# Optimization experiments

Measured on AMD Instinct MI355X. Metric: run time of the kernel, lower is better.

Reference implementation:

```python
import jax
import jax.numpy as jnp
from jax import lax

D_MODEL = 1024
BATCH = 32
SEQ = 2048
DEC_BATCH = 32
DEC_SEQ = 32
PAST_LEN = 4096

CHUNK = 64
N_META = 16
Q_BLOCK = 128
EPS = 1e-6
NEG = -1e30
MLA_HEADS = 8
QK_NOPE = 64
QK_ROPE = 32
V_DIM = 64
Q_LORA = 256
KV_LORA = 128
ROPE_BASE = 10000.0
ATTN_SCALE = (QK_NOPE + QK_ROPE) ** -0.5
MLA_DIM = MLA_HEADS * V_DIM
MLA_COLS = Q_LORA + KV_LORA + QK_ROPE
RWKV_HEADS = 8
RWKV_HEAD = 64
RWKV_DIM = RWKV_HEADS * RWKV_HEAD
DECAY_LORA = 64
AAA_LORA = 64
GATE_LORA = 128
LNX_EPS = 64e-5
RWKV_COLS = 3 * RWKV_DIM + DECAY_LORA + AAA_LORA + GATE_LORA
IN_COLS = MLA_COLS + RWKV_COLS
MIX_DIM = MLA_DIM + RWKV_DIM
D_FF = -(-8 * D_MODEL // (3 * 256)) * 256


def rmsnorm(x, g, eps=EPS):
    xf = x.astype(jnp.float32)
    y = xf * lax.rsqrt(jnp.mean(xf * xf, axis=-1, keepdims=True) + eps)
    return (y * g.astype(jnp.float32)).astype(x.dtype)


def rope(x, pos):
    half = x.shape[-1] // 2
    inv = ROPE_BASE ** (-jnp.arange(half, dtype=jnp.float32) / half)
    ang = pos.astype(jnp.float32)[:, None] * inv[None, :]
    shape = (ang.shape[0],) + (1,) * (x.ndim - 3) + (half,)
    cos = jnp.cos(ang).reshape(shape).astype(x.dtype)
    sin = jnp.sin(ang).reshape(shape).astype(x.dtype)
    x1, x2 = x[..., :half], x[..., half:]
    return jnp.concatenate([x1 * cos - x2 * sin, x1 * sin + x2 * cos], axis=-1)


def mla_kv_rows(p_mla, pos, kv_norm_g, kn_rope_g):
    c = rmsnorm(p_mla[..., Q_LORA:Q_LORA + KV_LORA], kv_norm_g)
    kr = rope(rmsnorm(p_mla[..., Q_LORA + KV_LORA:MLA_COLS], kn_rope_g), pos)
    return c, kr


def mla_queries(p_mla, pos, q_norm_g, w_q_up, qn_nope_g, qn_rope_g):
    b, l = p_mla.shape[:2]
    ql = rmsnorm(p_mla[..., :Q_LORA], q_norm_g)
    q = (ql @ w_q_up).reshape(b, l, MLA_HEADS, QK_NOPE + QK_ROPE)
    qn = rmsnorm(q[..., :QK_NOPE], qn_nope_g)
    qr = rope(rmsnorm(q[..., QK_NOPE:], qn_rope_g), pos)
    return qn, qr


def expand_latent(c, w_kv_up, kn_nope_g):
    b, l = c.shape[:2]
    kv = (c @ w_kv_up).reshape(b, l, MLA_HEADS, QK_NOPE + V_DIM)
    return rmsnorm(kv[..., :QK_NOPE], kn_nope_g), kv[..., QK_NOPE:]


def attend_block(qn, qr, q_chunk, kn, kr, v, k_chunk):
    s = jnp.einsum('bqhd,bkhd->bhqk', qn, kn) + jnp.einsum('bqhr,bkr->bhqk', qr, kr)
    s = s.astype(jnp.float32) * ATTN_SCALE
    mask = k_chunk[None, :] <= q_chunk[:, None]
    s = jnp.where(mask[None, None], s, NEG)
    p = jax.nn.softmax(s, axis=-1).astype(v.dtype)
    return jnp.einsum('bhqk,bkhd->bqhd', p, v)


def prompt_attention(qn, qr, q_chunk, kn, kr, v, k_chunk):
    b, s = qn.shape[:2]
    nb = s // Q_BLOCK

    def blocks(t):
        return jnp.swapaxes(t.reshape((b, nb, Q_BLOCK) + t.shape[2:]), 0, 1)

    out = lax.map(lambda a: attend_block(a[0], a[1], a[2], kn, kr, v, k_chunk),
                  (blocks(qn), blocks(qr), q_chunk.reshape(nb, Q_BLOCK)))
    return jnp.swapaxes(out, 0, 1).reshape(b, s, MLA_DIM)


def heads(t):
    return t.reshape(t.shape[:-1] + (RWKV_HEADS, RWKV_HEAD))


def rwkv_inputs(p_rw, prev, mu_shift, w0, w2, a0, a2, k_k, k_a):
    shifted = jnp.concatenate([prev[:, None, :].astype(p_rw.dtype), p_rw[:, :-1]], axis=1)
    xm = p_rw + (shifted - p_rw) * mu_shift
    o = RWKV_DIM
    r, k, v = xm[..., :o], xm[..., o:2 * o], xm[..., 2 * o:3 * o]
    wl = xm[..., 3 * o:3 * o + DECAY_LORA]
    al = xm[..., 3 * o + DECAY_LORA:3 * o + DECAY_LORA + AAA_LORA]
    gl = xm[..., 3 * o + DECAY_LORA + AAA_LORA:]
    w_log = -jax.nn.softplus(-(w0 + jnp.tanh(wl) @ w2).astype(jnp.float32)) - 0.5
    decay = jnp.exp(-jnp.exp(w_log))
    a = jax.nn.sigmoid((a0 + al @ a2).astype(jnp.float32))
    kk = heads((k * k_k).astype(jnp.float32))
    kk = kk / jnp.maximum(jnp.sqrt(jnp.sum(kk * kk, axis=-1, keepdims=True)), 1e-12)
    k_eff = k.astype(jnp.float32) * (1.0 + (a - 1.0) * k_a.astype(jnp.float32))
    return (heads(r.astype(jnp.float32)), heads(decay), heads(k_eff),
            heads(v.astype(jnp.float32)), kk, heads(a), gl)


def wkv_scan(s0, r, w, k, v, kk, a):
    def step(S, inp):
        r_t, w_t, k_t, v_t, kk_t, a_t = inp
        sa = jnp.einsum('bhvk,bhk->bhv', S, -kk_t)
        S = (S * w_t[:, :, None, :] + sa[..., None] * (kk_t * a_t)[:, :, None, :]
             + v_t[..., None] * k_t[:, :, None, :])
        return S, jnp.einsum('bhvk,bhk->bhv', S, r_t)

    xs = tuple(jnp.swapaxes(t, 0, 1) for t in (r, w, k, v, kk, a))
    S, ys = lax.scan(step, s0.astype(jnp.float32), xs)
    return S, jnp.swapaxes(ys, 0, 1)


def rwkv_out(y, r, k, v, gl, g2, r_k, lnx_g, lnx_b):
    b, l = y.shape[:2]
    mean = jnp.mean(y, axis=-1, keepdims=True)
    var = jnp.mean(jnp.square(y - mean), axis=-1, keepdims=True)
    yn = ((y - mean) * lax.rsqrt(var + LNX_EPS)).reshape(b, l, RWKV_DIM)
    yn = yn * lnx_g.astype(jnp.float32) + lnx_b.astype(jnp.float32)
    bonus = (jnp.sum(r * k * r_k.astype(jnp.float32), axis=-1, keepdims=True) * v).reshape(b, l, RWKV_DIM)
    g = jax.nn.sigmoid(gl) @ g2
    return (yn + bonus).astype(gl.dtype) * g


def layer_tail(x, attn, rw, attn_out_g, w_out, norm_ffn_g, w_gate, w_up, w_down):
    mix = jnp.concatenate([rmsnorm(attn, attn_out_g), rw], axis=-1)
    h = x + mix @ w_out
    u = rmsnorm(h, norm_ffn_g)
    return h + (jax.nn.silu(u @ w_gate) * (u @ w_up)) @ w_down


def setup_inputs(seed: int = 0) -> dict:
    key = jax.random.key(seed)
    ks = jax.random.split(key, 40)

    def nrm(k, shape, scale):
        return jax.random.normal(k, shape, jnp.float32) * scale

    return {
        'x_prompt': nrm(ks[0], (BATCH, SEQ, D_MODEL), 1.0),
        'x_sample': nrm(ks[1], (DEC_BATCH, DEC_SEQ, D_MODEL), 1.0),
        'cache_kv_latent': nrm(ks[2], (DEC_BATCH, PAST_LEN, KV_LORA), 1.0),
        'cache_k_rope': nrm(ks[3], (DEC_BATCH, PAST_LEN, QK_ROPE), 1.0),
        'state_wkv': nrm(ks[4], (DEC_BATCH, RWKV_HEADS, RWKV_HEAD, RWKV_HEAD), 0.1),
        'state_shift': nrm(ks[5], (DEC_BATCH, RWKV_COLS), 1.0),
        'meta_tokens': nrm(ks[6], (N_META, D_MODEL), 1.0),
        'norm_mix_g': 1.0 + nrm(ks[7], (D_MODEL,), 0.02),
        'w_in': nrm(ks[8], (D_MODEL, IN_COLS), D_MODEL ** -0.5),
        'q_norm_g': 1.0 + nrm(ks[9], (Q_LORA,), 0.02),
        'w_q_up': nrm(ks[10], (Q_LORA, MLA_HEADS * (QK_NOPE + QK_ROPE)), Q_LORA ** -0.5),
        'kv_norm_g': 1.0 + nrm(ks[11], (KV_LORA,), 0.02),
        'w_kv_up': nrm(ks[12], (KV_LORA, MLA_HEADS * (QK_NOPE + V_DIM)), KV_LORA ** -0.5),
        'qn_nope_g': 1.0 + nrm(ks[13], (QK_NOPE,), 0.02),
        'qn_rope_g': 1.0 + nrm(ks[14], (QK_ROPE,), 0.02),
        'kn_nope_g': 1.0 + nrm(ks[15], (QK_NOPE,), 0.02),
        'kn_rope_g': 1.0 + nrm(ks[16], (QK_ROPE,), 0.02),
        'attn_out_g': 1.0 + nrm(ks[17], (MLA_DIM,), 0.02),
        'mu_shift': jax.random.uniform(ks[18], (RWKV_COLS,), jnp.float32, 0.0, 1.0),
        'w0': jax.random.uniform(ks[19], (RWKV_DIM,), jnp.float32, -6.0, -1.0),
        'w2': nrm(ks[20], (DECAY_LORA, RWKV_DIM), 0.1 * DECAY_LORA ** -0.5),
        'a0': nrm(ks[21], (RWKV_DIM,), 0.1),
        'a2': nrm(ks[22], (AAA_LORA, RWKV_DIM), 0.5 * AAA_LORA ** -0.5),
        'g2': nrm(ks[23], (GATE_LORA, RWKV_DIM), GATE_LORA ** -0.5),
        'k_k': 0.85 + nrm(ks[24], (RWKV_DIM,), 0.02),
        'k_a': 1.0 + nrm(ks[25], (RWKV_DIM,), 0.02),
        'r_k': nrm(ks[26], (RWKV_HEADS, RWKV_HEAD), 0.1),
        'lnx_g': 1.0 + nrm(ks[27], (RWKV_DIM,), 0.02),
        'lnx_b': nrm(ks[28], (RWKV_DIM,), 0.02),
        'w_out': nrm(ks[29], (MIX_DIM, D_MODEL), MIX_DIM ** -0.5),
        'norm_ffn_g': 1.0 + nrm(ks[30], (D_MODEL,), 0.02),
        'w_gate': nrm(ks[31], (D_MODEL, D_FF), D_MODEL ** -0.5),
        'w_up': nrm(ks[32], (D_MODEL, D_FF), D_MODEL ** -0.5),
        'w_down': nrm(ks[33], (D_FF, D_MODEL), D_FF ** -0.5),
    }


def reference(x_prompt, x_sample, cache_kv_latent, cache_k_rope, state_wkv, state_shift,
              meta_tokens, norm_mix_g, w_in, q_norm_g, w_q_up, kv_norm_g, w_kv_up,
              qn_nope_g, qn_rope_g, kn_nope_g, kn_rope_g, attn_out_g, mu_shift, w0, w2,
              a0, a2, g2, k_k, k_a, r_k, lnx_g, lnx_b, w_out, norm_ffn_g, w_gate, w_up, w_down):
    b, s = x_prompt.shape[:2]
    L = N_META + s
    xf = jnp.concatenate([jnp.broadcast_to(meta_tokens.astype(x_prompt.dtype)[None], (b, N_META, D_MODEL)),
                          x_prompt], axis=1)
    proj = rmsnorm(xf, norm_mix_g) @ w_in
    p_mla, p_rw = proj[..., :MLA_COLS], proj[..., MLA_COLS:]
    pos = jnp.arange(L, dtype=jnp.int32)
    k_chunk = jnp.concatenate([jnp.full((N_META,), -1, jnp.int32),
                               jnp.arange(s, dtype=jnp.int32) // CHUNK])
    q_chunk = jnp.arange(s, dtype=jnp.int32) // CHUNK
    c_p, kr_p = mla_kv_rows(p_mla, pos, kv_norm_g, kn_rope_g)
    kn_p, v_p = expand_latent(c_p, w_kv_up, kn_nope_g)
    qn_p, qr_p = mla_queries(p_mla[:, N_META:], pos[N_META:], q_norm_g, w_q_up, qn_nope_g, qn_rope_g)
    attn_p = prompt_attention(qn_p, qr_p, q_chunk, kn_p, kr_p, v_p, k_chunk)
    r, w, k, v, kk, a, gl = rwkv_inputs(p_rw, jnp.zeros((b, RWKV_COLS), p_rw.dtype),
                                        mu_shift, w0, w2, a0, a2, k_k, k_a)
    wkv_p, y_rw = wkv_scan(jnp.zeros((b, RWKV_HEADS, RWKV_HEAD, RWKV_HEAD), jnp.float32),
                           r, w, k, v, kk, a)
    rw_p = rwkv_out(y_rw[:, N_META:], r[:, N_META:], k[:, N_META:], v[:, N_META:],
                    gl[:, N_META:], g2, r_k, lnx_g, lnx_b)
    y_prompt = layer_tail(x_prompt, attn_p, rw_p, attn_out_g, w_out, norm_ffn_g, w_gate, w_up, w_down)
    shift_p = p_rw[:, -1]

    db, ds = x_sample.shape[:2]
    past = cache_kv_latent.shape[1]
    proj_s = rmsnorm(x_sample, norm_mix_g) @ w_in
    ps_mla, ps_rw = proj_s[..., :MLA_COLS], proj_s[..., MLA_COLS:]
    pos_s = past + jnp.arange(ds, dtype=jnp.int32)
    c_s, kr_s = mla_kv_rows(ps_mla, pos_s, kv_norm_g, kn_rope_g)
# ... rest of the reference not shown
```

## Files before the change

kernel.hip:

```cpp
#include <hip/hip_runtime.h>
#include <hip/hip_cooperative_groups.h>
#include <cstdio>
#include <cstdint>
namespace cg = cooperative_groups;

namespace pg8 {
#define PG8_LAS __attribute__((address_space(3)))
typedef unsigned short bf16_t;
typedef short bf16x8 __attribute__((ext_vector_type(8)));
typedef float f32x4 __attribute__((ext_vector_type(4)));
typedef unsigned u32x4 __attribute__((ext_vector_type(4)));
constexpr int BM = 256, BK = 64, HALF = 128, HTB = HALF * BK * 2  , STAGE_BYTES = 8 * HTB, NXCD = 8, WGM = 8;

__host__ __device__ __forceinline__ int lds_byte(int r, int c) { const int st = (r >> 4) * 2 + (c >> 5), rr = r & 15, cc = c & 31, ob = rr * 64 + cc * 2; return st * 1024 + (ob ^ (((ob >> 9) & 1) << 5)); }
__host__ __device__ __forceinline__ void stage_rc(int b, int& R, int& C) { const int st = b / 1024, sb = b % 1024, swz = sb ^ (((sb >> 9) & 1) << 5); R = (st >> 1) * 16 + swz / 64; C = (st & 1) * 32 + (swz % 64) / 2; }
__host__ __device__ __forceinline__ int perm32(int rho) { const int n = rho >> 4, i = rho & 15; return 8 * (i >> 2) + 4 * n + (i & 3); }

struct Unit { int pm, pn, kc; };
struct Gemm { const bf16_t* A; const bf16_t* Bt; int M, N, K, Kc, wv; };

struct StaticOrder {
    int nM, nN, nwg, G, c;
    __host__ __device__ void init(int M, int N, int G_, int c_) { nM = M / BM; nN = N / BM; nwg = nM * nN; G = G_; c = c_; }
    __host__ __device__ bool next(int i, Unit& u) const {
// ... 109 lines not shown
#pragma unroll
                    for (int n = 0; n < 2; ++n) acc[a][b][m][n] = (f32x4){0.f, 0.f, 0.f, 0.f};
        cur = nxt; cA = nA; cB = nB; ++ui;
        if constexpr (ALIGN_EPI) { if (wr == 1) PG8_BAR; }
    }
    PG8_WAIT_V(0);
    if constexpr (!ALIGN_EPI) { if (wr == 0) PG8_BAR; }
    PG8_BAR;
    if constexpr (Epi::AFTER_DRAIN) { E.fused(acc, cur, wr, wc, fr, fq, lds, wid, lane); S.done(cur); }
#undef PG8_SA
#undef PG8_SB
#undef PG8_STAGE
#undef PG8_LDA
#undef PG8_LDB
#undef PG8_MMA
#undef PG8_WAIT_V
#undef PG8_WAIT_L
#undef PG8_BAR
#undef PG8_SCHED
}
}

#define LAS __attribute__((address_space(3)))
typedef unsigned short bf16_t;
typedef float f32x4 __attribute__((ext_vector_type(4)));
typedef float f32x2 __attribute__((ext_vector_type(2)));
typedef float f32x16 __attribute__((ext_vector_type(16)));
typedef unsigned u32x4 __attribute__((ext_vector_type(4)));
typedef unsigned u32x2 __attribute__((ext_vector_type(2)));
typedef short bf16x8 __attribute__((ext_vector_type(8)));

constexpr int DM = 1024, NB = 32, SEQ = 2048, NMETA = 16, LP = 2064, DSQ = 32, PAST = 4096, KSAMP = 4128;
constexpr int MP = NB * LP;
constexpr int MS = NB * DSQ;
constexpr int M1 = MP + MS;
constexpr int M2P = NB * SEQ;
constexpr int M2 = M2P + MS;
constexpr int KPB = 2112;
constexpr int MKP = NB * KPB;
constexpr int MK = MKP + NB * KSAMP;
constexpr int NPROJ = 2304, INCOLS = 2208, RW0 = 416, RWC = 1792, DFF = 2816;
constexpr float EPS = 1e-6f, LNX_EPS = 64e-5f;
constexpr float QSCALE = 0.10206207261596577f * 1.4426950408889634f;

constexpr size_t OFF_YP = 0, OFF_YS = 67108864, OFF_KVP = 68157440, OFF_KRP = 76611584, OFF_WKVP = 78725120, OFF_SHP = 79773696,
                 OFF_KVS = 79831040, OFF_KRS = 79962112, OFF_WKVS = 79994880, OFF_SHS = 81043456;

constexpr size_t MiB = 1u << 20;
constexpr size_t WS_WIN = 0, WS_WQ = 5 * MiB, WS_WKV = 6 * MiB, WS_WL = 7 * MiB, WS_WOUT = 8 * MiB, WS_WGU = 10 * MiB, WS_WDN = 22 * MiB;
constexpr size_t WS_CTL = 28 * MiB;
constexpr size_t WS_XN = 32 * MiB, WS_PROJ = 163 * MiB;
constexpr size_t WS_CALL = 32 * MiB, WS_KRALL = 81 * MiB, WS_QL = 94 * MiB, WS_LIN = 127 * MiB;
constexpr size_t WS_RKV = 460 * MiB, WS_Q = 163 * MiB, WS_E = 262 * MiB, WS_A = 328 * MiB, WS_G = 394 * MiB;
constexpr size_t WS_MIX = 657 * MiB, WS_KN = 262 * MiB, WS_V = 457 * MiB, WS_ATT = 787 * MiB;
constexpr size_t WS_H = 32 * MiB, WS_U = 292 * MiB, WS_ACT = 422 * MiB;
constexpr size_t WS_HS = 790 * MiB;
constexpr size_t WS_PB5 = 430 * MiB, WS_PB7 = 300 * MiB;
constexpr size_t WS_NEED = 852 * MiB;
constexpr int LDS_BYTES = 139264;

struct P {
    const float *xp, *xs, *ckv, *ckr, *swkv, *sshift, *meta, *g_mix, *w_in, *g_q, *w_qup, *g_kv, *w_kvup, *g_qn, *g_qr, *g_kn, *g_kr, *g_ao,
                *mu, *w0, *w2, *a0, *a2, *g2, *k_k, *k_a, *r_k, *lnx_g, *lnx_b, *w_out, *g_ffn, *w_gate, *w_up, *w_down;
    float* out; unsigned char* ws;
};
__device__ __forceinline__ int lane_id() { int l; asm volatile("v_mbcnt_lo_u32_b32 %0, -1, 0\n\tv_mbcnt_hi_u32_b32 %0, -1, %0" : "=v"(l)); return l; }

__device__ __forceinline__ float bf2f(unsigned b) { return __uint_as_float(b << 16); }
__device__ __forceinline__ float bflo(unsigned w) { return __uint_as_float(w << 16); }
__device__ __forceinline__ float bfhi(unsigned w) { return __uint_as_float(w & 0xffff0000u); }
__device__ __forceinline__ unsigned pk2(float lo, float hi) { return pg8::cvt_pk_bf16(lo, hi); }
__device__ __forceinline__ float wave_sum(float v) {
#pragma unroll
    for (int o = 1; o < 64; o <<= 1) v += __shfl_xor(v, o);
    return v;
}
__device__ __forceinline__ float red16(float v) { v += __shfl_xor(v, 1); v += __shfl_xor(v, 2); v += __shfl_xor(v, 4); v += __shfl_xor(v, 8); return v; }
__device__ __forceinline__ float sigmoidf_(float x) { return 1.0f / (1.0f + __expf(-x)); }
__device__ __forceinline__ void rope_cs(float pos, int j, float& c, float& s) {
    const float inv = exp2f(-0.8304820237218406f * (float)j);
    const float ang = pos * inv;
    const float k = rintf(ang * 0.15915494309189535f);
    float r = fmaf(-k, 6.2831854820251465f, ang); r = fmaf(-k, -1.7484555e-7f, r);
    s = __sinf(r); c = __cosf(r);
}
__device__ __forceinline__ float row_pos(int row1) { return row1 < MP ? (float)(row1 % LP) : (float)(PAST + ((row1 - MP) & 31)); }

namespace pg8 {
struct EpiStore {
    static constexpr bool PERM = true, AFTER_DRAIN = false;
    bf16_t* O; int ldc;
    __device__ __forceinline__ void operator()(const f32x4 (&acc)[2][2][4][2], const Unit& u, int wr, int wc, int fr, int fq) const {
        const int row0 = u.pm * BM + wr * 64 + fr, col0 = u.pn * BM + wc * 32 + 8 * fq;
#pragma unroll
        for (int ai = 0; ai < 2; ++ai)
#pragma unroll
            for (int m = 0; m < 4; ++m) { bf16_t* rowp = O + (size_t)(row0 + ai * HALF + m * 16) * ldc + col0;
#pragma unroll
                for (int bj = 0; bj < 2; ++bj) { const f32x4 v0 = acc[ai][bj][m][0], v1 = acc[ai][bj][m][1]; u32x4 w;
                    w.x = cvt_pk_bf16(v0[0], v0[1]); w.y = cvt_pk_bf16(v0[2], v0[3]); w.z = cvt_pk_bf16(v1[0], v1[1]); w.w = cvt_pk_bf16(v1[2], v1[3]);
                    *(u32x4*)(rowp + bj * HALF) = w; } }
    }
};
struct EpiKV {
    static constexpr bool PERM = true, AFTER_DRAIN = false;
    bf16_t* KN; bf16_t* V; const float* gk;
    __device__ __forceinline__ void operator()(const f32x4 (&acc)[2][2][4][2], const Unit& u, int wr, int wc, int fr, int fq) const {
        const int slot = u.pn * 4 + wc, h = slot & 7;
        const size_t off0 = (size_t)(u.pm * BM + wr * 64 + fr) * 512 + h * 64 + 8 * fq;
        if (slot >= 8) {
#pragma unroll
            for (int ai = 0; ai < 2; ++ai)
// ... 351 lines not shown
__device__ __forceinline__ f32x2 hi2(f32x4 v) { return __builtin_shufflevector(v, v, 2, 3); }
__device__ __forceinline__ f32x2 fma2(f32x2 a, f32x2 b, f32x2 c) { return __builtin_elementwise_fma(a, b, c); }
__device__ __forceinline__ float sv_row(f32x2 (&S)[4], const ScanVec& s, float vi) {
    f32x2 a1 = S[0] * lo2(s.k0), a2 = S[0] * lo2(s.q0);
    a1 = fma2(S[1], hi2(s.k0), a1); a2 = fma2(S[1], hi2(s.q0), a2);
    a1 = fma2(S[2], lo2(s.k1), a1); a2 = fma2(S[2], lo2(s.q1), a2);
    a1 = fma2(S[3], hi2(s.k1), a1); a2 = fma2(S[3], hi2(s.q1), a2);
    const float d1 = red8(a1.x + a1.y), d2 = red8(a2.x + a2.y);
    const float sa = -d1;
    const float y = d2 + sa * s.sc[0] + vi * s.sc[1];
    const f32x2 sa2 = {sa, sa}, vi2 = {vi, vi};
    S[0] = fma2(S[0], lo2(s.w0), fma2(sa2, lo2(s.b0), vi2 * lo2(s.e0)));
    S[1] = fma2(S[1], hi2(s.w0), fma2(sa2, hi2(s.b0), vi2 * hi2(s.e0)));
    S[2] = fma2(S[2], lo2(s.w1), fma2(sa2, lo2(s.b1), vi2 * lo2(s.e1)));
    S[3] = fma2(S[3], hi2(s.w1), fma2(sa2, hi2(s.b1), vi2 * hi2(s.e1)));
    return y;
}
__device__ __forceinline__ void sv_step(f32x2 (&S0)[4], f32x2 (&S1)[4], const ScanVec& s, LAS float* Yc, int t, int i2, int j) {
    const float y0 = sv_row(S0, s, s.vi0), y1 = sv_row(S1, s, s.vi1);
    if (j == 0) { Yc[t * 64 + i2] = y0; Yc[t * 64 + 32 + i2] = y1; }
}
__device__ __forceinline__ void scan_stage_c(const ScanConst& C, const LAS float* buf, const LAS float* Yc, int tl, int dq, bool valid, u32x2 graw, bf16_t* dst) {
    const f32x4 y = *(const LAS f32x4*)(Yc + tl * 64 + 4 * dq);
    const float mean = red16d((y[0] + y[1]) + (y[2] + y[3])) * (1.0f / 64.0f);
    const f32x4 d = y - mean;
    const float var = red16d((d[0] * d[0] + d[1] * d[1]) + (d[2] * d[2] + d[3] * d[3])) * (1.0f / 64.0f);
    const f32x4 v = *(const LAS f32x4*)(buf + 10240 + tl * 64 + 4 * dq);
    const float bon = buf[12288 + tl * 4 + 2];
    if (valid) {
        const float rstd = rsqrtf(var + LNX_EPS);
        const f32x4 g = {bflo(graw.x), bfhi(graw.x), bflo(graw.y), bfhi(graw.y)};
        const f32x4 o = (d * rstd * C.lg + C.lb + v * bon) * g;
        u32x2 w; w.x = pk2(o[0], o[1]); w.y = pk2(o[2], o[3]);
        *(u32x2*)dst = w;
    }
}

constexpr int BG_PER_UNIT = 20480;
constexpr size_t BG_NV1 = (size_t)NB * PAST * 128 / 4;
__device__ __forceinline__ bool bg_load(const P& p, int uu, int li, f32x4& v) {
    if (uu < 0 || li >= BG_PER_UNIT) return false;
    const size_t g = (size_t)uu * BG_PER_UNIT + li;
    v = g < BG_NV1 ? *(const f32x4*)(p.ckv + g * 4) : *(const f32x4*)(p.ckr + (g - BG_NV1) * 4);
    return true;
}
__device__ __forceinline__ void bg_store(const P& p, int uu, int li, const f32x4& v) {
    const size_t g = (size_t)uu * BG_PER_UNIT + li;
    u32x2 w; w.x = pk2(v[0], v[1]); w.y = pk2(v[2], v[3]);
    if (g < BG_NV1) { const size_t idx = g * 4; const int b = (int)(idx / ((size_t)PAST * 128)); const size_t rem = idx - (size_t)b * PAST * 128;
        *(u32x2*)((bf16_t*)(p.ws + WS_CALL) + ((size_t)MKP + (size_t)b * KSAMP) * 128 + rem) = w; }
    else { const size_t idx = (g - BG_NV1) * 4; const int b = (int)(idx / ((size_t)PAST * 32)); const size_t rem = idx - (size_t)b * PAST * 32;
        *(u32x2*)((bf16_t*)(p.ws + WS_KRALL) + ((size_t)MKP + (size_t)b * KSAMP) * 32 + rem) = w; }
}

__device__ __forceinline__ void scan_unit(const P& p, int wv, LAS unsigned char* lds, int row1_base, int nsteps, const float* s0, float* s_out, int first_out, int row2_base, int h, int bg_unit) {
    const int tid_l = wv * 64 + lane_id(); const int tid = tid_l;
    const bool is_rec = tid < 256;
    LAS float* BUF = (LAS float*)lds;
    LAS float* Y = BUF + 2 * SC_BUF;
    const bf16_t* RKV = (const bf16_t*)(p.ws + WS_RKV); const bf16_t* LO = (const bf16_t*)(p.ws + WS_E);
    bf16_t* MIX = (bf16_t*)(p.ws + WS_MIX);
    const int nch = (nsteps + 31) >> 5;
    __syncthreads();
    if (is_rec) {
        const int i2 = tid >> 3, j = tid & 7;
        f32x2 S0[4], S1[4];
        if (s0) { const f32x4 a = *(const f32x4*)(s0 + i2 * 64 + 8 * j), b = *(const f32x4*)(s0 + i2 * 64 + 8 * j + 4), c = *(const f32x4*)(s0 + (i2 + 32) * 64 + 8 * j), d = *(const f32x4*)(s0 + (i2 + 32) * 64 + 8 * j + 4);
            S0[0] = lo2(a); S0[1] = hi2(a); S0[2] = lo2(b); S0[3] = hi2(b); S1[0] = lo2(c); S1[1] = hi2(c); S1[2] = lo2(d); S1[3] = hi2(d); }
        else {
#pragma unroll
            for (int cc = 0; cc < 4; ++cc) { S0[cc] = (f32x2){0.f, 0.f}; S1[cc] = (f32x2){0.f, 0.f}; } }
        const unsigned lbase = (unsigned)(unsigned long long)BUF;
        __syncthreads();
        for (int c = 0; c < nch; ++c) {
            const int c0 = c * 32, T = (nsteps - c0) < 32 ? (nsteps - c0) : 32;
            LAS float* Yc = Y + (c & 1) * 2048;
            const unsigned bb = lbase + (unsigned)(c & 1) * (SC_BUF * 4u);
            unsigned a_vec = bb + 32u * j, a_sc = bb, a_v = bb + 4u * i2;
            ScanVec va, vb;
            sv_issue(va, a_vec, a_sc, a_v); sv_wait(va);
            for (int t = 0; t < T; t += 2) {
                sv_issue(vb, a_vec + 256u, a_sc + 16u, a_v + 256u);
                sv_step(S0, S1, va, Yc, t, i2, j);
                sv_wait(vb);
                const unsigned adv = (t + 2 < T) ? 2u : 1u;
                a_vec += 256u * adv; a_sc += 16u * adv; a_v += 256u * adv;
                sv_issue(va, a_vec, a_sc, a_v);
                sv_step(S0, S1, vb, Yc, t + 1, i2, j);
                sv_wait(va);
            }
            __syncthreads();
        }
        float* so = s_out + i2 * 64 + 8 * j;
        *(f32x4*)so = (f32x4){S0[0].x, S0[0].y, S0[1].x, S0[1].y}; *(f32x4*)(so + 4) = (f32x4){S0[2].x, S0[2].y, S0[3].x, S0[3].y};
        *(f32x4*)(so + 2048) = (f32x4){S1[0].x, S1[0].y, S1[1].x, S1[1].y}; *(f32x4*)(so + 2052) = (f32x4){S1[2].x, S1[2].y, S1[3].x, S1[3].y};
    } else {
        const int ptid = tid - 256, tt = ptid >> 4, dq = ptid & 15, hc = h * 64 + 4 * dq;
        ScanConst C;
        C.kk = *(const f32x4*)(p.k_k + hc); C.ka = *(const f32x4*)(p.k_a + hc); C.rk = *(const f32x4*)(p.r_k + hc);
        C.lg = *(const f32x4*)(p.lnx_g + hc); C.lb = *(const f32x4*)(p.lnx_b + hc); C.w0 = *(const f32x4*)(p.w0 + hc); C.a0 = *(const f32x4*)(p.a0 + hc);
        ScanPre pa, pb; ScanKeep kdummy;
        pa.r = pa.k = pa.v = pa.lw = pa.la = pa.g = (u32x2){0u, 0u}; pb = pa;
        if (tt < nsteps) scan_load(pa, RKV, LO, (size_t)(row1_base + tt), hc);
        if (tt + 16 < nsteps) scan_load(pb, RKV, LO, (size_t)(row1_base + tt + 16), hc);
        if (tt < nsteps) scan_stage_a(pa, C, BUF, tt, dq, kdummy);
        if (tt + 16 < nsteps) scan_stage_a(pb, C, BUF, tt + 16, dq, kdummy);
        if (32 + tt < nsteps) scan_load(pa, RKV, LO, (size_t)(row1_base + 32 + tt), hc);
        if (48 + tt < nsteps) scan_load(pb, RKV, LO, (size_t)(row1_base + 48 + tt), hc);
        __syncthreads();
        for (int c = 0; c < nch; ++c) {
            const int c0 = c * 32;
            f32x4 bg0, bg1; const int bgl0 = (2 * c) * 256 + ptid, bgl1 = (2 * c + 1) * 256 + ptid;
            const bool hb0 = bg_load(p, bg_unit, bgl0, bg0), hb1 = bg_load(p, bg_unit, bgl1, bg1);
            if (c >= 1) {
                const int pc0 = c0 - 32; const LAS float* bufp = BUF + ((c - 1) & 1) * SC_BUF; const LAS float* Yp = Y + ((c - 1) & 1) * 2048;
                const int tok0 = pc0 + tt, tok1 = pc0 + tt + 16;
                const bool v0 = tok0 >= first_out, v1 = tok1 >= first_out;
                u32x2 g0 = {0u, 0u}, g1 = {0u, 0u};
                if (v0) g0 = *(const u32x2*)(LO + (size_t)(row1_base + tok0) * 1536 + 1024 + hc);
                if (v1) g1 = *(const u32x2*)(LO + (size_t)(row1_base + tok1) * 1536 + 1024 + hc);
                scan_stage_c(C, bufp, Yp, tt, dq, v0, g0, MIX + (size_t)(row2_base + tok0 - first_out) * 1024 + 512 + hc);
                scan_stage_c(C, bufp, Yp, tt + 16, dq, v1, g1, MIX + (size_t)(row2_base + tok1 - first_out) * 1024 + 512 + hc);
            }
            if (c0 + 32 + tt < nsteps) scan_stage_a(pa, C, BUF + ((c + 1) & 1) * SC_BUF, tt, dq, kdummy);
            if (c0 + 48 + tt < nsteps) scan_stage_a(pb, C, BUF + ((c + 1) & 1) * SC_BUF, tt + 16, dq, kdummy);
            if (c0 + 64 + tt < nsteps) scan_load(pa, RKV, LO, (size_t)(row1_base + c0 + 64 + tt), hc);
            if (c0 + 80 + tt < nsteps) scan_load(pb, RKV, LO, (size_t)(row1_base + c0 + 80 + tt), hc);
            if (hb0) bg_store(p, bg_unit, bgl0, bg0);
            if (hb1) bg_store(p, bg_unit, bgl1, bg1);
            __syncthreads();
        }
        {
            const int c = nch - 1, pc0 = c * 32, T = nsteps - pc0; const LAS float* bufp = BUF + (c & 1) * SC_BUF; const LAS float* Yp = Y + (c & 1) * 2048;
            const int tok0 = pc0 + tt, tok1 = pc0 + tt + 16;
            const bool v0 = tt < T && tok0 >= first_out, v1 = tt + 16 < T && tok1 >= first_out;
            u32x2 g0 = {0u, 0u}, g1 = {0u, 0u};
            if (v0) g0 = *(const u32x2*)(LO + (size_t)(row1_base + tok0) * 1536 + 1024 + hc);
            if (v1) g1 = *(const u32x2*)(LO + (size_t)(row1_base + tok1) * 1536 + 1024 + hc);
            scan_stage_c(C, bufp, Yp, tt, dq, v0, g0, MIX + (size_t)(row2_base + tok0 - first_out) * 1024 + 512 + hc);
            scan_stage_c(C, bufp, Yp, tt + 16, dq, v1, g1, MIX + (size_t)(row2_base + tok1 - first_out) * 1024 + 512 + hc);
        }
    }
}
__device__ __forceinline__ void phase_scan(const P& p, int wv, LAS unsigned char* lds) {
    for (int u = blockIdx.x; u < 512; u += gridDim.x) {
        const int uu = u & 255, b = uu >> 3, h = uu & 7;
        if (u < 256) scan_unit(p, wv, lds, b * LP, LP, nullptr, p.out + OFF_WKVP + (size_t)uu * 4096, NMETA, b * SEQ, h, uu);
        else scan_unit(p, wv, lds, MP + b * DSQ, DSQ, p.swkv + (size_t)uu * 4096, p.out + OFF_WKVS + (size_t)uu * 4096, 0, M2P + b * DSQ, h, -1);
    }
}

__device__ __forceinline__ int crow(int r, int hi) { return (r & 3) + 8 * (r >> 2) + 4 * hi; }
constexpr float ATT_THR = 12.0f;
__device__ __forceinline__ float xhalf_max(float v) { const auto rr = __builtin_amdgcn_permlane32_swap(__float_as_uint(v), __float_as_uint(v), false, false); return fmaxf(__uint_as_float(rr[0]), __uint_as_float(rr[1])); }
__device__ __forceinline__ float xhalf_sum(float v) { const auto rr = __builtin_amdgcn_permlane32_swap(__float_as_uint(v), __float_as_uint(v), false, false); return __uint_as_float(rr[0]) + __uint_as_float(rr[1]); }
__device__ __forceinline__ void att_blk(const LAS unsigned char* Kc, const LAS unsigned char* Vimg, const bf16x8 (&qf)[6], float& m, float& l, f32x16 (&O)[2], int lane, int nmask) {
    const int q = lane & 31, hi = lane >> 5;
    f32x16 s; const float nm = -m;
#pragma unroll
    for (int r = 0; r < 16; ++r) s[r] = nm;
#pragma unroll
    for (int i = 0; i < 6; ++i) { const bf16x8 kf = *(const LAS bf16x8*)(Kc + q * 208 + (16 * i + 8 * hi) * 2); s = __builtin_amdgcn_mfma_f32_32x32x16_bf16(kf, qf[i], s, 0, 0, 0); }
    if (nmask > 0) {
#pragma unroll
        for (int r = 0; r < 16; ++r) if (crow(r, hi) < nmask) s[r] = -1e30f; }
    float mx = fmaxf(s[0], s[1]);
#pragma unroll
    for (int r = 2; r < 16; r += 2) mx = fmaxf(fmaxf(mx, s[r]), s[r + 1]);
    if (__builtin_amdgcn_ballot_w64(mx > ATT_THR) != 0ull) {
        const float delta = fmaxf(xhalf_max(mx), 0.f), alpha = __builtin_amdgcn_exp2f(-delta);
        m += delta; l *= alpha;
#pragma unroll
        for (int r = 0; r < 16; ++r) { O[0][r] *= alpha; O[1][r] *= alpha; s[r] -= delta; }
    }
    float rsum = 0.f;
#pragma unroll
    for (int r = 0; r < 16; ++r) { s[r] = __builtin_amdgcn_exp2f(s[r]); rsum += s[r]; }
    l += rsum;
    bf16x8 pb[2];
#pragma unroll
    for (int i = 0; i < 2; ++i) { u32x4 w; w.x = pk2(s[8 * i + 0], s[8 * i + 1]); w.y = pk2(s[8 * i + 2], s[8 * i + 3]); w.z = pk2(s[8 * i + 4], s[8 * i + 5]); w.w = pk2(s[8 * i + 6], s[8 * i + 7]);
        pb[i] = __builtin_bit_cast(bf16x8, w); }
    typedef short v4i16_t __attribute__((ext_vector_type(4)));
    const int li = lane & 15, g16 = lane >> 4;
    const LAS unsigned char* vb = Vimg + (4 * hi + (li >> 2)) * 192 + (16 * (g16 & 1) + 4 * (li & 3)) * 2;
#pragma unroll
    for (int db = 0; db < 2; ++db)
#pragma unroll
        for (int i = 0; i < 2; ++i) {
            const v4i16_t lo = __builtin_amdgcn_ds_read_tr16_b64_v4i16((LAS v4i16_t*)(vb + (16 * i) * 192 + 64 * db));
            const v4i16_t hh = __builtin_amdgcn_ds_read_tr16_b64_v4i16((LAS v4i16_t*)(vb + (16 * i + 8) * 192 + 64 * db));
            const bf16x8 vf = {lo[0], lo[1], lo[2], lo[3], hh[0], hh[1], hh[2], hh[3]};
            O[db] = __builtin_amdgcn_mfma_f32_32x32x16_bf16(vf, pb[i], O[db], 0, 0, 0); }
}
__device__ __forceinline__ void att_tile64(const LAS unsigned char* Kc, const LAS unsigned char* Vimg, const bf16x8 (&qf)[6], float& m, float& l, f32x16 (&O)[2], int lane) {
    const int q = lane & 31, hi = lane >> 5;
    f32x16 s0, s1; const float nm = -m;
#pragma unroll
    for (int r = 0; r < 16; ++r) { s0[r] = nm; s1[r] = nm; }
#pragma unroll
    for (int i = 0; i < 6; ++i) {
        const bf16x8 k0 = *(const LAS bf16x8*)(Kc + q * 208 + (16 * i + 8 * hi) * 2), k1 = *(const LAS bf16x8*)(Kc + (32 + q) * 208 + (16 * i + 8 * hi) * 2);
        s0 = __builtin_amdgcn_mfma_f32_32x32x16_bf16(k0, qf[i], s0, 0, 0, 0); s1 = __builtin_amdgcn_mfma_f32_32x32x16_bf16(k1, qf[i], s1, 0, 0, 0); }
    float mx = fmaxf(s0[0], s1[0]);
#pragma unroll
    for (int r = 1; r < 16; ++r) mx = fmaxf(fmaxf(mx, s0[r]), s1[r]);
    if (__builtin_amdgcn_ballot_w64(mx > ATT_THR) != 0ull) {
        const float delta = fmaxf(xhalf_max(mx), 0.f), alpha = __builtin_amdgcn_exp2f(-delta);
// ... 56 lines not shown
}

constexpr int AT_KB = 64 * 208, AT_VB = 64 * 192, AT_BUF = AT_KB + AT_VB;
__device__ __forceinline__ void attn_prompt_unit(const P& p, int wv, LAS unsigned char* lds, int b, int h) {
    const int tid_l = wv * 64 + lane_id(); const int tid = tid_l, lane = tid & 63, w = tid >> 6, q = lane & 31, hi = lane >> 5;
    const bf16_t* Qb = (const bf16_t*)(p.ws + WS_Q); const bf16_t* KN = (const bf16_t*)(p.ws + WS_KN); const bf16_t* Vb = (const bf16_t*)(p.ws + WS_V);
    const bf16_t* KR = (const bf16_t*)(p.ws + WS_KRALL); bf16_t* ATT = (bf16_t*)(p.ws + WS_ATT);
    const int key = tid >> 3, part = tid & 7, key2 = tid >> 2, part2 = tid & 3;
    const size_t rowk_b = (size_t)b * KPB;
    for (int qt = 0; qt < 8; ++qt) {
        const size_t row1 = (size_t)b * LP + NMETA + 256 * qt + 32 * w + q;
        bf16x8 qf[6];
        load_q(qf, Qb + row1 * 768 + h * 96, (float)(NMETA + 256 * qt + 32 * w + q), p.g_qn, p.g_qr, p.g_kn, hi);
        const int cmax = 4 * qt + (w >> 1) + 1, ntile = 4 * qt + 5;
        float m = 0.f, l = 0.f; f32x16 O[2];
#pragma unroll
        for (int r = 0; r < 16; ++r) { O[0][r] = 0.f; O[1][r] = 0.f; }
        u32x4 rkn0, rkr0, rv0, rkn1, rkr1, rv1;
        rkr0 = rkr1 = (u32x4){0u, 0u, 0u, 0u};
#define AT_LOAD(S, JT) do { const size_t rk_ = rowk_b + 64 * (size_t)(JT); \
            rkn##S = *(const u32x4*)(KN + (rk_ + key) * 512 + h * 64 + 8 * part); rv##S = *(const u32x4*)(Vb + (rk_ + key) * 512 + h * 64 + 8 * part); \
            if (tid < 256) rkr##S = *(const u32x4*)(KR + (rk_ + key2) * 32 + 8 * part2); } while (0)
#define AT_STAGE(S, BUFI) do { LAS unsigned char* Kc_ = lds + (BUFI) * AT_BUF; LAS unsigned char* VT_ = Kc_ + AT_KB; \
            *(LAS u32x4*)(Kc_ + key * 208 + part * 16) = rkn##S; if (tid < 256) *(LAS u32x4*)(Kc_ + key2 * 208 + 128 + part2 * 16) = rkr##S; \
            *(LAS u32x4*)(VT_ + key * 192 + part * 16) = rv##S; } while (0)
#define AT_COMPUTE(JT, BUFI) do { if ((JT) <= cmax) { const LAS unsigned char* Kc_ = lds + (BUFI) * AT_BUF; const LAS unsigned char* VT_ = Kc_ + AT_KB; \
            if ((JT) > 0) att_tile64(Kc_, VT_, qf, m, l, O, lane); else att_blk(Kc_ + 32 * 208, VT_ + 32 * 192, qf, m, l, O, lane, 16); } } while (0)
        AT_LOAD(0, 0); AT_LOAD(1, 1);
        for (int jt = 0; jt < ntile; jt += 2) {
            AT_STAGE(0, 0);
            if (jt + 2 < ntile) AT_LOAD(0, jt + 2);
            __syncthreads();
            AT_COMPUTE(jt, 0);
            if (jt + 1 < ntile) {
                AT_STAGE(1, 1);
                if (jt + 3 < ntile) AT_LOAD(1, jt + 3);
                __syncthreads();
                AT_COMPUTE(jt + 1, 1);
            }
        }
#undef AT_LOAD
#undef AT_STAGE
#undef AT_COMPUTE
        __syncthreads();
        const float il = 1.0f / xhalf_sum(l);
        const size_t row2 = (size_t)b * SEQ + 256 * qt + 32 * w + q;
#pragma unroll
        for (int db = 0; db < 2; ++db)
#pragma unroll
            for (int rg = 0; rg < 4; ++rg) { u32x2 wv; wv.x = pk2(O[db][4 * rg] * il, O[db][4 * rg + 1] * il); wv.y = pk2(O[db][4 * rg + 2] * il, O[db][4 * rg + 3] * il);
                *(u32x2*)(ATT + row2 * 512 + h * 64 + 32 * db + 8 * rg + 4 * hi) = wv; }
    }
}
typedef __bf16 bf16x2_cv __attribute__((ext_vector_type(2)));
__device__ __forceinline__ unsigned pk2c(float lo, float hi) { const f32x2 v = {lo, hi}; const bf16x2_cv b = __builtin_convertvector(v, bf16x2_cv); return __builtin_bit_cast(unsigned, b); }
constexpr int AS_WIMG = 128 * 272;
constexpr int AS_KB = 32 * 208, AS_VB = 32 * 192, AS_WB = AS_KB + AS_VB;
__device__ __forceinline__ void attn_sample_unit(const P& p, int wv, LAS unsigned char* lds, int b, int h) {
    const int tid_l = wv * 64 + lane_id(); const int tid = tid_l, lane = tid & 63, w = tid >> 6, q = lane & 31, hi = lane >> 5;
    const bf16_t* Qb = (const bf16_t*)(p.ws + WS_Q); const bf16_t* CA = (const bf16_t*)(p.ws + WS_CALL); const bf16_t* WKV = (const bf16_t*)(p.ws + WS_WKV);
    const bf16_t* KR = (const bf16_t*)(p.ws + WS_KRALL); bf16_t* ATT = (bf16_t*)(p.ws + WS_ATT);
    for (int e = tid; e < 128 * 16; e += 512) { const int j = e >> 4, ch = e & 15, d = j & 63, slot = (j < 64) ? h : 8 + h;
        const int prow = 256 * (slot >> 2) + 128 * (d >> 5) + 32 * (slot & 3) + (d & 31);
        *(LAS u32x4*)(lds + j * 272 + ch * 16) = *(const u32x4*)(WKV + (size_t)prow * 128 + 8 * ch); }
    const size_t row1 = (size_t)MP + b * DSQ + q;
    bf16x8 qf[6];
    load_q(qf, Qb + row1 * 768 + h * 96, (float)(PAST + q), p.g_qn, p.g_qr, p.g_kn, hi);
    float m = 0.f, l = 0.f; f32x16 O[2];
#pragma unroll
    for (int r = 0; r < 16; ++r) { O[0][r] = 0.f; O[1][r] = 0.f; }
    LAS unsigned char* Kc = lds + AS_WIMG + w * AS_WB; LAS unsigned char* VT = Kc + AS_KB;
    const size_t rowk_b = (size_t)MKP + (size_t)b * KSAMP;
    __syncthreads();
    bf16x8 cf[8]; u32x4 rr2[2];
#define AS_LOAD(JT) do { const size_t rk_ = rowk_b + 32 * (size_t)(JT); \
        _Pragma("unroll") for (int i = 0; i < 8; ++i) cf[i] = *(const bf16x8*)(CA + (rk_ + q) * 128 + 16 * i + 8 * hi); \
        _Pragma("unroll") for (int n = 0; n < 2; ++n) { const int key = (lane >> 2) + 16 * n, part = lane & 3; rr2[n] = *(const u32x4*)(KR + (rk_ + key) * 32 + 8 * part); } } while (0)
    AS_LOAD(w);
    for (int jt = w; jt < 129; jt += 8) {
#pragma unroll
        for (int n = 0; n < 2; ++n) { const int key = (lane >> 2) + 16 * n, part = lane & 3; *(LAS u32x4*)(Kc + key * 208 + 128 + part * 16) = rr2[n]; }
        {
            f32x16 k0, k1;
#pragma unroll
            for (int r = 0; r < 16; ++r) { k0[r] = 0.f; k1[r] = 0.f; }
#pragma unroll
            for (int i = 0; i < 8; ++i) {
                const bf16x8 w0 = *(const LAS bf16x8*)(lds + q * 272 + (16 * i + 8 * hi) * 2), w1 = *(const LAS bf16x8*)(lds + (32 + q) * 272 + (16 * i + 8 * hi) * 2);
                k0 = __builtin_amdgcn_mfma_f32_32x32x16_bf16(w0, cf[i], k0, 0, 0, 0); k1 = __builtin_amdgcn_mfma_f32_32x32x16_bf16(w1, cf[i], k1, 0, 0, 0); }
            float ss = 0.f;
#pragma unroll
            for (int r = 0; r < 16; ++r) ss += k0[r] * k0[r] + k1[r] * k1[r];
            const float rs = rsqrtf(xhalf_sum(ss) * (1.0f / 64.0f) + EPS);
#pragma unroll
            for (int rg = 0; rg < 4; ++rg) {
                u32x2 a; a.x = pk2c(k0[4 * rg] * rs, k0[4 * rg + 1] * rs); a.y = pk2c(k0[4 * rg + 2] * rs, k0[4 * rg + 3] * rs);
                *(LAS u32x2*)(Kc + q * 208 + (8 * rg + 4 * hi) * 2) = a;
                u32x2 c; c.x = pk2c(k1[4 * rg] * rs, k1[4 * rg + 1] * rs); c.y = pk2c(k1[4 * rg + 2] * rs, k1[4 * rg + 3] * rs);
                *(LAS u32x2*)(Kc + q * 208 + (32 + 8 * rg + 4 * hi) * 2) = c; }
        }
        {
            f32x16 v0, v1;
#pragma unroll
            for (int r = 0; r < 16; ++r) { v0[r] = 0.f; v1[r] = 0.f; }
#pragma unroll
            for (int i = 0; i < 8; ++i) {
                const bf16x8 w0 = *(const LAS bf16x8*)(lds + (64 + q) * 272 + (16 * i + 8 * hi) * 2), w1 = *(const LAS bf16x8*)(lds + (96 + q) * 272 + (16 * i + 8 * hi) * 2);
                v0 = __builtin_amdgcn_mfma_f32_32x32x16_bf16(w0, cf[i], v0, 0, 0, 0); v1 = __builtin_amdgcn_mfma_f32_32x32x16_bf16(w1, cf[i], v1, 0, 0, 0); }
// ... 167 lines not shown
        }
    }
    __syncthreads();
}

template <class Epi> __device__ __forceinline__ void run_gemm(int wv, LAS unsigned char* lds, const bf16_t* A, const bf16_t* Bt, int M, int N, int K, const Epi& E) {
    pg8::Gemm g{A, Bt, M, N, K, K, wv}; pg8::StaticOrder S; S.init(M, N, (int)gridDim.x, (int)blockIdx.x);
    pg8::gemm_phase<Epi, pg8::StaticOrder, true, true>(lds, g, S, E);
}

#ifndef PH_MASK
#define PH_MASK 0xFFFF
#endif
#ifndef PH_TWICE
#define PH_TWICE 0
#ifndef EXTRA_SYNCS
#define EXTRA_SYNCS 0
#endif
#endif
__device__ __forceinline__ void run_gemm_split(int wv, LAS unsigned char* lds, const bf16_t* A, const bf16_t* Bt, int N, int K, int Kc, int pm0, int npm, const pg8::EpiPartial& E) {
    pg8::Gemm g{A, Bt, 0, N, K, Kc, wv}; pg8::SplitOrder S{pm0, npm, N / 256, K / Kc, (int)gridDim.x, (int)blockIdx.x};
    pg8::gemm_phase<pg8::EpiPartial, pg8::SplitOrder, true, true, true>(lds, g, S, E);
}
__global__ void __launch_bounds__(512, 2) hymba_fwd(P p) {
    extern __shared__ __attribute__((aligned(16))) unsigned char lds_raw[];
    LAS unsigned char* lds = (LAS unsigned char*)lds_raw;
    cg::grid_group grid = cg::this_grid();
    unsigned char* ws = p.ws;
    volatile LAS unsigned* bst = (volatile LAS unsigned*)(lds + LDS_BYTES - 64);
    if (threadIdx.x < 16) bst[threadIdx.x] = 0u;
    __syncthreads();
    XcdBarrier xbar = xcd_barrier_post((unsigned*)(ws + WS_CTL), bst);
    const int wv = __builtin_amdgcn_readfirstlane((int)(threadIdx.x >> 6)); xbar.wv = wv;
#define GBAR() xcd_barrier(xbar)
    if (PH_MASK & 1) phase_e0(p, wv, lds);
    if (PH_TWICE & 1) { __syncthreads(); phase_e0(p, wv, lds); }
    if (p.ws == nullptr) grid.sync();
    GBAR();
    if (PH_MASK & 2) { pg8::EpiStore E{(bf16_t*)(ws + WS_PROJ), NPROJ}; run_gemm(wv, lds, (const bf16_t*)(ws + WS_XN), (const bf16_t*)(ws + WS_WIN), M1, NPROJ, 1024, E); }
    if (PH_TWICE & 2) { pg8::EpiStore E{(bf16_t*)(ws + WS_PROJ), NPROJ}; run_gemm(wv, lds, (const bf16_t*)(ws + WS_XN), (const bf16_t*)(ws + WS_WIN), M1, NPROJ, 1024, E); }
    GBAR();
    for (int es = 0; es < EXTRA_SYNCS; ++es) GBAR();
    if (PH_MASK & 4) phase_e1(p, wv);
    if (PH_TWICE & 4) phase_e1(p, wv);
    GBAR();
    if (PH_MASK & 16) { pg8::EpiStore E{(bf16_t*)(ws + WS_E), 1536}; run_gemm(wv, lds, (const bf16_t*)(ws + WS_LIN), (const bf16_t*)(ws + WS_WL), M1, 1536, 256, E); }
    if (PH_TWICE & 16) { pg8::EpiStore E{(bf16_t*)(ws + WS_E), 1536}; run_gemm(wv, lds, (const bf16_t*)(ws + WS_LIN), (const bf16_t*)(ws + WS_WL), M1, 1536, 256, E); }
    GBAR();
    if (PH_MASK & 32) phase_scan(p, wv, lds);
    if (PH_TWICE & 32) phase_scan(p, wv, lds);
    GBAR();
    if (PH_MASK & 8) { pg8::EpiStore E{(bf16_t*)(ws + WS_Q), 768}; run_gemm(wv, lds, (const bf16_t*)(ws + WS_QL), (const bf16_t*)(ws + WS_WQ), M1, 768, 256, E); }
    if (PH_TWICE & 8) { pg8::EpiStore E{(bf16_t*)(ws + WS_Q), 768}; run_gemm(wv, lds, (const bf16_t*)(ws + WS_QL), (const bf16_t*)(ws + WS_WQ), M1, 768, 256, E); }
    if (PH_MASK & 64) { pg8::EpiKV E{(bf16_t*)(ws + WS_KN), (bf16_t*)(ws + WS_V), p.g_kn}; run_gemm(wv, lds, (const bf16_t*)(ws + WS_CALL), (const bf16_t*)(ws + WS_WKV), MKP, 1024, 128, E); }
    if (PH_TWICE & 64) { pg8::EpiKV E{(bf16_t*)(ws + WS_KN), (bf16_t*)(ws + WS_V), p.g_kn}; run_gemm(wv, lds, (const bf16_t*)(ws + WS_CALL), (const bf16_t*)(ws + WS_WKV), MKP, 1024, 128, E); }
    GBAR();
    if (PH_MASK & 128) phase_attn(p, wv, lds);
    if (PH_TWICE & 128) phase_attn(p, wv, lds);
    GBAR();
    if (PH_MASK & 256) phase_e2(p, wv);
    if (PH_TWICE & 256) phase_e2(p, wv);
    GBAR();
    if (PH_MASK & 512) { pg8::EpiResToB16 E{(bf16_t*)(ws + WS_H), p.xp}; run_gemm(wv, lds, (const bf16_t*)(ws + WS_MIX), (const bf16_t*)(ws + WS_WOUT), M2P, 1024, 1024, E);
        pg8::EpiPartial E2{(float*)(ws + WS_PB5), M2P}; run_gemm_split(wv, lds, (const bf16_t*)(ws + WS_MIX), (const bf16_t*)(ws + WS_WOUT), 1024, 1024, 256, M2P / 256, MS / 256, E2); }
    GBAR();
    if (PH_MASK & 1024) phase_e3(p, wv);
    if (PH_TWICE & 1024) phase_e3(p, wv);
    GBAR();
    if (PH_MASK & 2048) { pg8::EpiSwiglu E{(bf16_t*)(ws + WS_ACT)}; run_gemm(wv, lds, (const bf16_t*)(ws + WS_U), (const bf16_t*)(ws + WS_WGU), M2, 2 * DFF, 1024, E); }
    if (PH_TWICE & 2048) { pg8::EpiSwiglu E{(bf16_t*)(ws + WS_ACT)}; run_gemm(wv, lds, (const bf16_t*)(ws + WS_U), (const bf16_t*)(ws + WS_WGU), M2, 2 * DFF, 1024, E); }
    GBAR();
    if (PH_MASK & 4096) { pg8::EpiOutFromB16 E{p.out, (const bf16_t*)(ws + WS_H)}; run_gemm(wv, lds, (const bf16_t*)(ws + WS_ACT), (const bf16_t*)(ws + WS_WDN), M2P, 1024, DFF, E);
        pg8::EpiPartial E2{(float*)(ws + WS_PB7), M2P}; run_gemm_split(wv, lds, (const bf16_t*)(ws + WS_ACT), (const bf16_t*)(ws + WS_WDN), 1024, DFF, 256, M2P / 256, MS / 256, E2); }
    GBAR();
    {
        const float* PB = (const float*)(ws + WS_PB7); float* ys = p.out + OFF_YS;
        const int tid_l = wv * 64 + lane_id();
        for (size_t e = (size_t)blockIdx.x * 512 + tid_l; e < (size_t)MS * 1024 / 4; e += (size_t)gridDim.x * 512) {
            f32x4 a = *(const f32x4*)(PB + 4 * e) + *(const f32x4*)((const float*)(ws + WS_HS) + 4 * e);
#pragma unroll
            for (int kc = 1; kc < 11; ++kc) a += *(const f32x4*)(PB + (size_t)kc * 1048576 + 4 * e);
            *(f32x4*)(ys + 4 * e) = a; }
    }
}

extern "C" void kernel_launch(void* const* d_in, const int* in_sizes, int n_in, void* d_out, int out_size, void* d_ws, size_t ws_size, hipStream_t stream) {
    static int grid_blocks = 0;
    if (grid_blocks == 0) {
        if (n_in != 34 || ws_size < WS_NEED) { fprintf(stderr, "kernel_launch: unexpected n_in %d / ws_size %zu\n", n_in, ws_size); grid_blocks = -1; return; }
        int dev = 0, cus = 0, per_cu = 0;
        hipGetDevice(&dev);
        hipDeviceGetAttribute(&cus, hipDeviceAttributeMultiprocessorCount, dev);
        if (hipFuncSetAttribute((const void*)hymba_fwd, hipFuncAttributeMaxDynamicSharedMemorySize, LDS_BYTES) != hipSuccess) { fprintf(stderr, "kernel_launch: hipFuncSetAttribute failed\n"); }
        if (hipOccupancyMaxActiveBlocksPerMultiprocessor(&per_cu, (const void*)hymba_fwd, 512, LDS_BYTES) != hipSuccess || per_cu < 1) per_cu = 1;
        (void)hipGetLastError();
        if (per_cu > 1) per_cu = 1;
        grid_blocks = cus * per_cu;
    }
    if (grid_blocks < 0) return;
    P p{};
    const float** f = (const float**)&p;
    for (int i = 0; i < 34; ++i) f[i] = (const float*)d_in[i];
    p.out = (float*)d_out; p.ws = (unsigned char*)d_ws;
    (void)hipMemsetAsync((char*)d_ws + WS_CTL, 0, 16384, stream);
    void* args[] = {&p};
    hipError_t e = hipLaunchCooperativeKernel((const void*)hymba_fwd, dim3(grid_blocks), dim3(512), args, LDS_BYTES, stream);
    if (e != hipSuccess) fprintf(stderr, "cooperative launch failed: %s (grid %d)\n", hipGetErrorString(e), grid_blocks);
}
// ... 1 lines not shown
```

Baseline: 3.018 ms.

## Overlap prompt KV latent expansion with RWKV scan in idle producer waves

```diff
diff --git a/kernel.hip b/kernel.hip
--- a/kernel.hip
+++ b/kernel.hip
@@ -185,12 +185,12 @@
 constexpr size_t WS_XN = 32 * MiB, WS_PROJ = 163 * MiB;
 constexpr size_t WS_CALL = 32 * MiB, WS_KRALL = 81 * MiB, WS_QL = 94 * MiB, WS_LIN = 127 * MiB;
 constexpr size_t WS_RKV = 460 * MiB, WS_Q = 163 * MiB, WS_E = 262 * MiB, WS_A = 328 * MiB, WS_G = 394 * MiB;
-constexpr size_t WS_MIX = 657 * MiB, WS_KN = 262 * MiB, WS_V = 457 * MiB, WS_ATT = 787 * MiB;
+constexpr size_t WS_MIX = 657 * MiB, WS_KN = 852 * MiB, WS_V = 920 * MiB, WS_ATT = 787 * MiB;
 constexpr size_t WS_H = 32 * MiB, WS_U = 292 * MiB, WS_ACT = 422 * MiB;
 constexpr size_t WS_HS = 790 * MiB;
 constexpr size_t WS_PB5 = 430 * MiB, WS_PB7 = 300 * MiB;
-constexpr size_t WS_NEED = 852 * MiB;
-constexpr int LDS_BYTES = 139264;
+constexpr size_t WS_NEED = 988 * MiB;
+constexpr int LDS_BYTES = 155648;
 
 struct P {
     const float *xp, *xs, *ckv, *ckr, *swkv, *sshift, *meta, *g_mix, *w_in, *g_q, *w_qup, *g_kv, *w_kvup, *g_qn, *g_qr, *g_kn, *g_kr, *g_ao,
@@ -648,6 +648,51 @@
     else { const size_t idx = (g - BG_NV1) * 4; const int b = (int)(idx / ((size_t)PAST * 32)); const size_t rem = idx - (size_t)b * PAST * 32;
         *(u32x2*)((bf16_t*)(p.ws + WS_KRALL) + ((size_t)MKP + (size_t)b * KSAMP) * 32 + rem) = w; }
 }
+
+typedef __bf16 bf16x2_bg __attribute__((ext_vector_type(2)));
+__device__ __forceinline__ unsigned pk2c(float lo, float hi) { const f32x2 v = {lo, hi}; const bf16x2_bg b = __builtin_convertvector(v, bf16x2_bg); return __builtin_bit_cast(unsigned, b); }
+__device__ __forceinline__ float xhalf_sum(float v) { const auto rr = __builtin_amdgcn_permlane32_swap(__float_as_uint(v), __float_as_uint(v), false, false); return __uint_as_float(rr[0]) + __uint_as_float(rr[1]); }
+__device__ __forceinline__ void bg_kv_tile(const P& p, const LAS unsigned char* Wimg, int b, int h, int tile, int lane) {
+    const int q = lane & 31, hi = lane >> 5;
+    const bf16_t* CA = (const bf16_t*)(p.ws + WS_CALL); bf16_t* KN = (bf16_t*)(p.ws + WS_KN); bf16_t* Vb = (bf16_t*)(p.ws + WS_V);
+    const size_t rk = (size_t)b * KPB + 32 * (size_t)tile + q;
+    bf16x8 cf[8];
+#pragma unroll
+    for (int i = 0; i < 8; ++i) cf[i] = *(const bf16x8*)(CA + rk * 128 + 16 * i + 8 * hi);
+    {
+        f32x16 k0, k1;
+#pragma unroll
+        for (int r = 0; r < 16; ++r) { k0[r] = 0.f; k1[r] = 0.f; }
+#pragma unroll
+        for (int i = 0; i < 8; ++i) {
+            const bf16x8 w0 = *(const LAS bf16x8*)(Wimg + q * 272 + (16 * i + 8 * hi) * 2), w1 = *(const LAS bf16x8*)(Wimg + (32 + q) * 272 + (16 * i + 8 * hi) * 2);
+            k0 = __builtin_amdgcn_mfma_f32_32x32x16_bf16(w0, cf[i], k0, 0, 0, 0); k1 = __builtin_amdgcn_mfma_f32_32x32x16_bf16(w1, cf[i], k1, 0, 0, 0); }
+        float ss = 0.f;
+#pragma unroll
+        for (int r = 0; r < 16; ++r) ss += k0[r] * k0[r] + k1[r] * k1[r];
+        const float rs = rsqrtf(xhalf_sum(ss) * (1.0f / 64.0f) + EPS);
+        bf16_t* dst = KN + rk * 512 + h * 64 + 4 * hi;
+#pragma unroll
+        for (int rg = 0; rg < 4; ++rg) {
+            u32x2 a; a.x = pk2c(k0[4 * rg] * rs, k0[4 * rg + 1] * rs); a.y = pk2c(k0[4 * rg + 2] * rs, k0[4 * rg + 3] * rs); *(u32x2*)(dst + 8 * rg) = a;
+            u32x2 c; c.x = pk2c(k1[4 * rg] * rs, k1[4 * rg + 1] * rs); c.y = pk2c(k1[4 * rg + 2] * rs, k1[4 * rg + 3] * rs); *(u32x2*)(dst + 32 + 8 * rg) = c; }
+    }
+    {
+        f32x16 v0, v1;
+#pragma unroll
+        for (int r = 0; r < 16; ++r) { v0[r] = 0.f; v1[r] = 0.f; }
+#pragma unroll
+        for (int i = 0; i < 8; ++i) {
+            const bf16x8 w0 = *(const LAS bf16x8*)(Wimg + (64 + q) * 272 + (16 * i + 8 * hi) * 2), w1 = *(const LAS bf16x8*)(Wimg + (96 + q) * 272 + (16 * i + 8 * hi) * 2);
+            v0 = __builtin_amdgcn_mfma_f32_32x32x16_bf16(w0, cf[i], v0, 0, 0, 0); v1 = __builtin_amdgcn_mfma_f32_32x32x16_bf16(w1, cf[i], v1, 0, 0, 0); }
+        bf16_t* dst = Vb + rk * 512 + h * 64 + 4 * hi;
+#pragma unroll
+        for (int rg = 0; rg < 4; ++rg) {
+            u32x2 a; a.x = pk2c(v0[4 * rg], v0[4 * rg + 1]); a.y = pk2c(v0[4 * rg + 2], v0[4 * rg + 3]); *(u32x2*)(dst + 8 * rg) = a;
+            u32x2 c; c.x = pk2c(v1[4 * rg], v1[4 * rg + 1]); c.y = pk2c(v1[4 * rg + 2], v1[4 * rg + 3]); *(u32x2*)(dst + 32 + 8 * rg) = c; }
+    }
+}
+constexpr int SC_WIMG_OFF = (2 * SC_BUF + 2 * 2048) * 4;
 
 __device__ __forceinline__ void scan_unit(const P& p, int wv, LAS unsigned char* lds, int row1_base, int nsteps, const float* s0, float* s_out, int first_out, int row2_base, int h, int bg_unit) {
     const int tid_l = wv * 64 + lane_id(); const int tid = tid_l;
@@ -703,6 +748,12 @@
         if (tt + 16 < nsteps) scan_stage_a(pb, C, BUF, tt + 16, dq, kdummy);
         if (32 + tt < nsteps) scan_load(pa, RKV, LO, (size_t)(row1_base + 32 + tt), hc);
         if (48 + tt < nsteps) scan_load(pb, RKV, LO, (size_t)(row1_base + 48 + tt), hc);
+        const LAS unsigned char* Wimg = lds + SC_WIMG_OFF;
+        if (bg_unit >= 0) {
+            const bf16_t* WKV = (const bf16_t*)(p.ws + WS_WKV);
+            for (int e = ptid; e < 128 * 16; e += 256) { const int jr = e >> 4, ch = e & 15, d = jr & 63, slot = (jr < 64) ? h : 8 + h;
+                const int prow = 256 * (slot >> 2) + 128 * (d >> 5) + 32 * (slot & 3) + (d & 31);
+                *(LAS u32x4*)(lds + SC_WIMG_OFF + jr * 272 + ch * 16) = *(const u32x4*)(WKV + (size_t)prow * 128 + 8 * ch); } }
         __syncthreads();
         for (int c = 0; c < nch; ++c) {
             const int c0 = c * 32;
@@ -724,6 +775,10 @@
             if (c0 + 80 + tt < nsteps) scan_load(pb, RKV, LO, (size_t)(row1_base + c0 + 80 + tt), hc);
             if (hb0) bg_store(p, bg_unit, bgl0, bg0);
             if (hb1) bg_store(p, bg_unit, bgl1, bg1);
+            if (bg_unit >= 0 && (c % 3) == 0) {
+                const int pw = ptid >> 6, tile = pw + 4 * (c / 3);
+                if (tile < KPB / 32) bg_kv_tile(p, Wimg, bg_unit >> 3, h, tile, ptid & 63);
+            }
             __syncthreads();
         }
         {
@@ -749,7 +804,6 @@
 __device__ __forceinline__ int crow(int r, int hi) { return (r & 3) + 8 * (r >> 2) + 4 * hi; }
 constexpr float ATT_THR = 12.0f;
 __device__ __forceinline__ float xhalf_max(float v) { const auto rr = __builtin_amdgcn_permlane32_swap(__float_as_uint(v), __float_as_uint(v), false, false); return fmaxf(__uint_as_float(rr[0]), __uint_as_float(rr[1])); }
-__device__ __forceinline__ float xhalf_sum(float v) { const auto rr = __builtin_amdgcn_permlane32_swap(__float_as_uint(v), __float_as_uint(v), false, false); return __uint_as_float(rr[0]) + __uint_as_float(rr[1]); }
 __device__ __forceinline__ void att_blk(const LAS unsigned char* Kc, const LAS unsigned char* Vimg, const bf16x8 (&qf)[6], float& m, float& l, f32x16 (&O)[2], int lane, int nmask) {
     const int q = lane & 31, hi = lane >> 5;
     f32x16 s; const float nm = -m;
@@ -912,8 +966,6 @@
                 *(u32x2*)(ATT + row2 * 512 + h * 64 + 32 * db + 8 * rg + 4 * hi) = wv; }
     }
 }
-typedef __bf16 bf16x2_cv __attribute__((ext_vector_type(2)));
-__device__ __forceinline__ unsigned pk2c(float lo, float hi) { const f32x2 v = {lo, hi}; const bf16x2_cv b = __builtin_convertvector(v, bf16x2_cv); return __builtin_bit_cast(unsigned, b); }
 constexpr int AS_WIMG = 128 * 272;
 constexpr int AS_KB = 32 * 208, AS_VB = 32 * 192, AS_WB = AS_KB + AS_VB;
 __device__ __forceinline__ void attn_sample_unit(const P& p, int wv, LAS unsigned char* lds, int b, int h) {
@@ -1187,8 +1239,6 @@
     GBAR();
     if (PH_MASK & 8) { pg8::EpiStore E{(bf16_t*)(ws + WS_Q), 768}; run_gemm(wv, lds, (const bf16_t*)(ws + WS_QL), (const bf16_t*)(ws + WS_WQ), M1, 768, 256, E); }
     if (PH_TWICE & 8) { pg8::EpiStore E{(bf16_t*)(ws + WS_Q), 768}; run_gemm(wv, lds, (const bf16_t*)(ws + WS_QL), (const bf16_t*)(ws + WS_WQ), M1, 768, 256, E); }
-    if (PH_MASK & 64) { pg8::EpiKV E{(bf16_t*)(ws + WS_KN), (bf16_t*)(ws + WS_V), p.g_kn}; run_gemm(wv, lds, (const bf16_t*)(ws + WS_CALL), (const bf16_t*)(ws + WS_WKV), MKP, 1024, 128, E); }
-    if (PH_TWICE & 64) { pg8::EpiKV E{(bf16_t*)(ws + WS_KN), (bf16_t*)(ws + WS_V), p.g_kn}; run_gemm(wv, lds, (const bf16_t*)(ws + WS_CALL), (const bf16_t*)(ws + WS_WKV), MKP, 1024, 128, E); }
     GBAR();
     if (PH_MASK & 128) phase_attn(p, wv, lds);
     if (PH_TWICE & 128) phase_attn(p, wv, lds);
```

After: 2.970 ms. About the same (-1.6%).
